# Kernel tuning notes

Measured on AMD Instinct MI355X. Metric: run time of the kernel, lower is better.

The kernel has to match this reference:

```python
import math
import jax
import jax.numpy as jnp
from jax import lax

D_MODEL = 1024
BATCH = 1
SEQ = 16384
DEPTH = 2
DEC_BATCH = 32
DEC_SEQ = 1
PAST_LEN = 16384

N_EVEN = (DEPTH + 1) // 2
N_ODD = DEPTH // 2
S5_WIDTH = D_MODEL // 2
S5_GROUP = 16
S5_GROUPS = S5_WIDTH // S5_GROUP
S5_STATE = 64
SGU_WIDTH = D_MODEL // 2
SGU_HEADS = 4
SGU_HEAD_DIM = SGU_WIDTH // SGU_HEADS
CHUNK = 128
EVEN_IN = S5_WIDTH + 2 * SGU_WIDTH
HEAD_DIM = 64
N_HEADS = D_MODEL // HEAD_DIM
ROT_DIM = HEAD_DIM // 4
ROPE_THETA = 500000.0
DIL_BRANCHES = ((128, 1), (512, 4), (2048, 16))
BAND = 128
WIN_MAX = 2048
D_FF = ((8 * D_MODEL // 3 + 127) // 128) * 128
CONV_W = 3
EPS = 1e-6
NEG_INF = -1e30


def rms_norm(x, g):
    x32 = x.astype(jnp.float32)
    y = x32 * lax.rsqrt(jnp.mean(x32 * x32, axis=-1, keepdims=True) + EPS)
    return (y * g.astype(jnp.float32)).astype(x.dtype)


def ada_modulation(c, w, b):
    mod = jax.nn.silu(c) @ w + b
    return jnp.split(mod[:, None, :], 6, axis=-1)


def partial_rope(x, pos):
    half = ROT_DIM // 2
    inv = jnp.power(ROPE_THETA, -jnp.arange(half, dtype=jnp.float32) * 2.0 / ROT_DIM)
    ang = pos.astype(jnp.float32)[:, None] * inv[None, :]
    cos = jnp.cos(ang)[None, :, None, :]
    sin = jnp.sin(ang)[None, :, None, :]
    x32 = x.astype(jnp.float32)
    x1 = x32[..., :half]
    x2 = x32[..., half:ROT_DIM]
    out = jnp.concatenate([x1 * cos - x2 * sin, x1 * sin + x2 * cos, x32[..., ROT_DIM:]], axis=-1)
    return out.astype(x.dtype)


def s5_mixer(xa, h0_re, h0_im, lam_re, lam_im, log_dt, b_re, b_im, c_re, c_im, d_skip, w_glu, b_glu):
    f32 = jnp.float32
    bsz, L, _ = xa.shape
    u = xa.astype(f32).reshape(bsz, L, S5_GROUPS, S5_GROUP)
    dt = jnp.exp(log_dt.astype(f32))[:, None]
    lr = lam_re.astype(f32)
    li = lam_im.astype(f32)
    mag = jnp.exp(lr * dt)
    ar = mag * jnp.cos(li * dt)
    ai = mag * jnp.sin(li * dt)
    den = lr * lr + li * li
    fr = ((ar - 1.0) * lr + ai * li) / den
    fi = (ai * lr - (ar - 1.0) * li) / den
    br = b_re.astype(f32)
    bi = b_im.astype(f32)
    bbr = fr[..., None] * br - fi[..., None] * bi
    bbi = fr[..., None] * bi + fi[..., None] * br
    ur = jnp.einsum('blgp,gnp->blgn', u, bbr)
    ui = jnp.einsum('blgp,gnp->blgn', u, bbi)
    h0r = h0_re.astype(f32)
    h0i = h0_im.astype(f32)
    ur = ur.at[:, 0].add(ar * h0r - ai * h0i)
    ui = ui.at[:, 0].add(ar * h0i + ai * h0r)

    def combine(e1, e2):
        a1r, a1i, b1r, b1i = e1
        a2r, a2i, b2r, b2i = e2
        return (a2r * a1r - a2i * a1i, a2r * a1i + a2i * a1r,
                a2r * b1r - a2i * b1i + b2r, a2r * b1i + a2i * b1r + b2i)

    _, _, hr, hi = lax.associative_scan(
        combine, (jnp.broadcast_to(ar, ur.shape), jnp.broadcast_to(ai, ur.shape), ur, ui), axis=1)
    y = (jnp.einsum('blgn,gpn->blgp', hr, c_re.astype(f32))
         - jnp.einsum('blgn,gpn->blgp', hi, c_im.astype(f32))
         + d_skip.astype(f32).reshape(S5_GROUPS, S5_GROUP) * u)
    y = jax.nn.gelu(y.reshape(bsz, L, S5_WIDTH))
    out = y * jax.nn.sigmoid(y @ w_glu.astype(f32) + b_glu.astype(f32))
    return out.astype(xa.dtype), hr[:, -1].astype(h0_re.dtype), hi[:, -1].astype(h0_im.dtype)


def sgu_mixer(u, v, ln_g, ln_b, w_s, b_s):
    bsz, L, _ = v.shape
    v32 = v.astype(jnp.float32)
    mu = jnp.mean(v32, axis=-1, keepdims=True)
    var = jnp.mean(jnp.square(v32 - mu), axis=-1, keepdims=True)
    vn = ((v32 - mu) * lax.rsqrt(var + EPS) * ln_g.astype(jnp.float32) + ln_b.astype(jnp.float32)).astype(v.dtype)
    Lp = -(-L // CHUNK) * CHUNK
    vc = jnp.pad(vn, ((0, 0), (0, Lp - L), (0, 0))).reshape(bsz, Lp // CHUNK, CHUNK, SGU_HEADS, SGU_HEAD_DIM)
    causal = jnp.tril(jnp.ones((CHUNK, CHUNK), dtype=w_s.dtype))
    s = jnp.einsum('hij,bcjhe->bcihe', w_s * causal[None], vc) + b_s.T[None, None, :, :, None]
    s = s.reshape(bsz, Lp, SGU_WIDTH)[:, :L]
    return u * s, vn


def dilated_band(q, k, v, d):
    f32 = jnp.float32
    bsz, L, H, E = q.shape
    span = BAND * d
    Lp = -(-L // span) * span
    nb = Lp // span

    def to_sub(t):
        t = jnp.pad(t.astype(f32), ((0, 0), (0, Lp - L), (0, 0), (0, 0)))
        t = t.reshape(bsz, Lp // d, d, H, E).transpose(0, 2, 1, 3, 4)
        return t.reshape(bsz, d, nb, BAND, H, E)

    def with_prev(t):
        prev = jnp.concatenate([jnp.zeros_like(t[:, :, :1]), t[:, :, :-1]], axis=2)
        return jnp.concatenate([prev, t], axis=3)

    qb = to_sub(q)
    kk = with_prev(to_sub(k))
    vv = with_prev(to_sub(v))
    s = jnp.einsum('brnqhe,brnkhe->brnhqk', qb, kk) * (HEAD_DIM ** -0.5)
    i = jnp.arange(BAND)[:, None]
    j = jnp.arange(2 * BAND)[None, :]
    band = (j >= i) & (j <= i + BAND)
    mask = band[None] & ((jnp.arange(nb)[:, None, None] > 0) | (j >= BAND)[None])
    s = jnp.where(mask[None, None, :, None], s, NEG_INF)
    m = jnp.max(s, axis=-1)
    p = jnp.exp(s - m[..., None])
    den = jnp.sum(p, axis=-1)
    m = m.transpose(0, 1, 2, 4, 3)
    den = den.transpose(0, 1, 2, 4, 3)
    o = jnp.einsum('brnhqk,brnkhe->brnqhe', p, vv) / den[..., None]

    def from_sub(t):
        t = t.reshape((bsz, d, Lp // d) + t.shape[4:])
        t = jnp.moveaxis(t, 1, 2)
        t = t.reshape((bsz, Lp) + t.shape[3:])
        return t[:, :L]

    return from_sub(o), from_sub(m), from_sub(den)


def dilated_gather(q, k_all, v_all, window, d, n_past):
    f32 = jnp.float32
    Lq = q.shape[1]
    n_k = window // d + 1
    idx = n_past + jnp.arange(Lq)[:, None] - d * jnp.arange(n_k)[None, :]
    valid = idx >= 0
    idx = jnp.maximum(idx, 0)
    kg = k_all[:, idx].astype(f32)
    vg = v_all[:, idx].astype(f32)
    s = jnp.einsum('bqhe,bqkhe->bqhk', q.astype(f32), kg) * (HEAD_DIM ** -0.5)
    s = jnp.where(valid[None, :, None, :], s, NEG_INF)
    m = jnp.max(s, axis=-1)
    p = jnp.exp(s - m[..., None])
    den = jnp.sum(p, axis=-1)
    o = jnp.einsum('bqhk,bqkhe->bqhe', p, vg) / den[..., None]
    return o, m, den


def merge_branches(parts):
    o = jnp.stack([pt[0] for pt in parts])
    m = jnp.stack([pt[1] for pt in parts])
    den = jnp.stack([pt[2] for pt in parts])
    w = den * jnp.exp(m - jnp.max(m, axis=0, keepdims=True))
    return jnp.sum(w[..., None] * o, axis=0) / jnp.sum(w, axis=0)[..., None]


def conv_ffn(h, buf, w_up, conv_w, conv_b, w_down):
    L = h.shape[1]
    up = h @ w_up
    a = up[..., :D_FF]
    g = up[..., D_FF:]
    xa = jnp.concatenate([buf.astype(a.dtype), a], axis=1)
    y = conv_b
    for tap in range(CONV_W):
        y = y + conv_w[tap] * xa[:, tap:tap + L]
    out = (jax.nn.gelu(y) * g) @ w_down
    return out, xa[:, L:]


def trunk(x, c, is_prompt, s5_re0, s5_im0, ck, cv, conv0, p):
    bsz, L, _ = x.shape
    pos = jnp.arange(L, dtype=jnp.int32) + (0 if is_prompt else PAST_LEN)
    s5r, s5i, vrows, ks, vs, convs = [], [], [], [], [], []
    for layer in range(DEPTH):
        sh1, sc1, g1, sh2, sc2, g2 = ada_modulation(c, p['ada_w'][layer], p['ada_b'][layer])
        h = rms_norm(x, p['norm_g'][layer, 0]) * (1 + sc1) + sh1
        if layer % 2 == 0:
            e = layer // 2
            proj = h @ p['ev_w_in'][e]
            xa = proj[..., :S5_WIDTH]
            u = jax.nn.gelu(proj[..., S5_WIDTH:S5_WIDTH + SGU_WIDTH])
            v = jax.nn.gelu(proj[..., S5_WIDTH + SGU_WIDTH:])
            a_out, hr, hi = s5_mixer(xa, s5_re0[e], s5_im0[e], p['s5_lam_re'][e], p['s5_lam_im'][e],
                                     p['s5_log_dt'][e], p['s5_b_re'][e], p['s5_b_im'][e], p['s5_c_re'][e],
                                     p['s5_c_im'][e], p['s5_d'][e], p['s5_w_glu'][e], p['s5_b_glu'][e])
            b_out, vn = sgu_mixer(u, v, p['sg_ln_g'][e], p['sg_ln_b'][e], p['sg_w'][e], p['sg_b'][e])
            mix = jnp.concatenate([a_out, b_out], axis=-1) @ p['ev_w_out'][e]
            s5r.append(hr)
            s5i.append(hi)
            vrows.append(vn)
        else:
            o_i = layer // 2
            qkv = (h @ p['od_w_qkv'][o_i]).reshape(bsz, L, 3, N_HEADS, HEAD_DIM)
            q = partial_rope(qkv[:, :, 0], pos)
            k = partial_rope(qkv[:, :, 1], pos)
            v = qkv[:, :, 2]
            if is_prompt:
                parts = [dilated_band(q, k, v, d) for (_, d) in DIL_BRANCHES]
                keep = min(WIN_MAX, L)
                ks.append(k[:, L - keep:])
                vs.append(v[:, L - keep:])
            else:
                n_past = ck.shape[2]
                k_all = jnp.concatenate([ck[o_i].astype(k.dtype), k], axis=1)
                v_all = jnp.concatenate([cv[o_i].astype(v.dtype), v], axis=1)
                parts = [dilated_gather(q, k_all, v_all, w, d, n_past) for (w, d) in DIL_BRANCHES]
                ks.append(k)
                vs.append(v)
            att = merge_branches(parts).astype(x.dtype)
            mix = att.reshape(bsz, L, N_HEADS * HEAD_DIM) @ p['od_w_o'][o_i]
        x = x + g1 * mix
        h = rms_norm(x, p['norm_g'][layer, 1]) * (1 + sc2) + sh2
        ff, buf = conv_ffn(h, conv0[layer], p['ffn_w_up'][layer], p['ffn_conv_w'][layer],
                           p['ffn_conv_b'][layer], p['ffn_w_down'][layer])
# ... rest of the reference not shown
```

## Files before the change

kernel.hip:

```cpp
#include <hip/hip_runtime.h>
#include <hip/hip_cooperative_groups.h>
#include <cstdio>
#include <cstdint>
namespace pg8 {
#define PG8_LAS __attribute__((address_space(3)))
typedef unsigned short bf16_t;
typedef short bf16x8 __attribute__((ext_vector_type(8)));
typedef float f32x4 __attribute__((ext_vector_type(4)));
typedef unsigned u32x4 __attribute__((ext_vector_type(4)));
constexpr int BM = 256, BK = 64, HALF = 128, HTB = HALF * BK * 2  , STAGE_BYTES = 8 * HTB, NXCD = 8, WGM = 8;

__host__ __device__ __forceinline__ int lds_byte(int r, int c) { const int st = (r >> 4) * 2 + (c >> 5), rr = r & 15, cc = c & 31, ob = rr * 64 + cc * 2; return st * 1024 + (ob ^ (((ob >> 9) & 1) << 5)); }
__host__ __device__ __forceinline__ void stage_rc(int b, int& R, int& C) { const int st = b / 1024, sb = b % 1024, swz = sb ^ (((sb >> 9) & 1) << 5); R = (st >> 1) * 16 + swz / 64; C = (st & 1) * 32 + (swz % 64) / 2; }
__host__ __device__ __forceinline__ int perm32(int rho) { const int n = rho >> 4, i = rho & 15; return 8 * (i >> 2) + 4 * n + (i & 3); }

struct Unit { int pm, pn; };
struct Gemm { const bf16_t* A; const bf16_t* Bt; int M, N, K; };

struct StaticOrder {
    int nM, nN, nwg, G, c;
    __host__ __device__ void init(int M, int N, int G_, int c_) { nM = M / BM; nN = N / BM; nwg = nM * nN; G = G_; c = c_; }
    __host__ __device__ bool next(int i, Unit& u) const {
        const long L = (long)i * G + c; if (L >= nwg) return false;
        int wgid = (int)L; { const int q = nwg / NXCD, r = nwg % NXCD, xcd = wgid % NXCD, off = wgid / NXCD; wgid = (xcd < r ? xcd * (q + 1) : r * (q + 1) + (xcd - r) * q) + off; }
// ... 56 lines not shown
};
struct EpiResid {
    static constexpr bool PERM = false, AFTER_DRAIN = false;
    float* X; const float* gate; int gstride; int lp; int mvalid;
    __device__ __forceinline__ void operator()(const f32x4 (&acc)[2][2][4][2], const Unit& u, int wr, int wc, int fr, int fq) const {
        const int row0 = u.pm * BM + wr * 64 + fr, col0 = u.pn * BM + wc * 32 + 4 * fq;
#pragma unroll
        for (int ai = 0; ai < 2; ++ai)
#pragma unroll
            for (int m = 0; m < 4; ++m) { const int r = row0 + ai * HALF + m * 16;
                if (r < mvalid) { const int mrow = r < lp ? 0 : (r - lp + 1); const float* gp = gate + (size_t)mrow * gstride; float* xp = X + (size_t)r * 1024;
#pragma unroll
                    for (int bj = 0; bj < 2; ++bj)
#pragma unroll
                        for (int n = 0; n < 2; ++n) { const int c = col0 + bj * HALF + n * 16; const f32x4 g = *(const f32x4*)(gp + c); f32x4 x = *(const f32x4*)(xp + c); x = x + g * acc[ai][bj][m][n]; *(f32x4*)(xp + c) = x; } } }
    }
};
template <class Epi, class Sched, bool ALIGN_EPI = false, bool SP2 = false>
__device__ __forceinline__ void gemm_phase(PG8_LAS unsigned char* lds, const Gemm g, const Sched& S, const Epi& E) {
    const int tid = threadIdx.x, wid = __builtin_amdgcn_readfirstlane(tid >> 6), lane = tid & 63, wr = wid >> 2, wc = wid & 3, fr = lane & 15, fq = lane >> 4;
    const int K = g.K, nt = K / BK;
    unsigned voffA[2], voffB[2];
#pragma unroll
    for (int i = 0; i < 2; ++i) { int R, C; stage_rc(tid * 16 + i * 8192, R, C); const int Rb = Epi::PERM ? ((R & ~31) + perm32(R & 31)) : R;
        voffA[i] = (unsigned)(R * K + C) * 2u; voffB[i] = (unsigned)(Rb * K + C) * 2u; }
    const size_t kstep = (size_t)(BK * 2);
    const size_t hstep = (size_t)HALF * K * 2;
    const size_t tstep = 2 * hstep;
    const unsigned ldsw = (unsigned)wid * 1024u;
    const int aoff = lds_byte(wr * 64 + fr, fq * 8), boff = lds_byte(wc * 32 + fr, fq * 8);
// ... 114 lines not shown
typedef short s16x4v __attribute__((ext_vector_type(4)));

constexpr int DM = 1024, LP = 16384, NS = 32, MV = LP + NS, MT = 16640;
constexpr int EIN = 1536, DFF = 2816, UPN = 5632, QKVN = 3072;
constexpr int NG = 32, NST = 64;
constexpr int CH = 128, NCH = LP / CH;
constexpr int MODROW = 6144, MODL = 33 * MODROW;
constexpr float EPS = 1e-6f;

enum { I_XP = 0, I_XS, I_CP, I_CS, I_S5RE, I_S5IM, I_CK, I_CV, I_CONV, I_ADAW, I_ADAB, I_NORMG, I_FING, I_WIN, I_WOUT, I_LAMRE, I_LAMIM, I_LOGDT, I_BRE, I_BIM, I_CRE, I_CIM,
       I_S5D, I_WGLU, I_BGLU, I_LNG, I_LNB, I_SGW, I_SGB, I_WQKV, I_WO, I_WUP, I_CONVW, I_CONVB, I_WDN, N_IN };
constexpr size_t O_YP = 0, O_YS = 16777216, O_S5RP = 16809984, O_S5IP = 16812032, O_S5RS = 16814080, O_S5IS = 16879616, O_SGUV = 16945152, O_KP = 16961536, O_VP = 19058688,
                 O_KS = 21155840, O_VS = 21188608, O_CONVP = 21221376, O_CONVS = 21232640, O_TOTAL = 21593088;
constexpr size_t MiB = 1u << 20;
constexpr size_t WS_CTL = 0, WS_WIN = 1 * MiB, WS_WGLU = 4 * MiB, WS_WOUT = 5 * MiB, WS_WQKV = 7 * MiB, WS_WO = 13 * MiB, WS_WUP0 = 15 * MiB, WS_WUP1 = 26 * MiB, WS_WDN0 = 37 * MiB,
                 WS_WDN1 = 43 * MiB, WS_MOD = 49 * MiB, WS_S5A = 51 * MiB, WS_S5BB = 52 * MiB, WS_KTAB = 53 * MiB, WS_ETAB = 54 * MiB, WS_G1 = 56 * MiB, WS_X = 64 * MiB, WS_H = 130 * MiB, WS_PROJ = 164 * MiB,
                 WS_Y = 214 * MiB, WS_MIX = 232 * MiB, WS_UP = 266 * MiB, WS_ACT = 446 * MiB, WS_QKV = 537 * MiB, WS_ATT = 636 * MiB, WS_SBUF = 670 * MiB, WS_HCAT = 686 * MiB, WS_END = 694 * MiB;
constexpr int LDS_BYTES = 147456;
constexpr int NPHASE = 22;

struct Params { const float* in[N_IN]; float* out; unsigned char* ws; int ph_lo, ph_hi; };

__device__ __forceinline__ unsigned f2bf(float f) { unsigned u = __builtin_bit_cast(unsigned, f); return (u + 0x7fffu + ((u >> 16) & 1u)) >> 16; }
__device__ __forceinline__ unsigned pk2(float lo, float hi) { return f2bf(lo) | (f2bf(hi) << 16); }
__device__ __forceinline__ float bflo(unsigned w) { return __uint_as_float(w << 16); }
__device__ __forceinline__ float bfhi(unsigned w) { return __uint_as_float(w & 0xffff0000u); }
__device__ __forceinline__ void unpack8(const u32x4 w, float (&f)[8]) { f[0] = bflo(w.x); f[1] = bfhi(w.x); f[2] = bflo(w.y); f[3] = bfhi(w.y); f[4] = bflo(w.z); f[5] = bfhi(w.z); f[6] = bflo(w.w); f[7] = bfhi(w.w); }
__device__ __forceinline__ float wave_sum(float v) {
#pragma unroll
    for (int o = 1; o < 64; o <<= 1) v += __shfl_xor(v, o);
    return v;
// ... 3 lines not shown
    for (int o = 1; o < 64; o <<= 1) v = fmaxf(v, __shfl_xor(v, o));
    return v;
}
__device__ __forceinline__ void sincos_red(float ang, float& s, float& c) {
    const double a = (double)ang; const double n = __builtin_rint(a * 0.15915494309189535); const float r = (float)(a - n * 6.283185307179586);
    s = __sinf(r); c = __cosf(r);
}
__device__ __forceinline__ float gelu_t(float x) { return pg8::gelu_tanh(x); }

__device__ __forceinline__ void s5_disc(const Params& P, int chn, float& ar, float& ai, float& fr, float& fi) {
    const float dt = expf(P.in[I_LOGDT][chn >> 6]), lr = P.in[I_LAMRE][chn], li = P.in[I_LAMIM][chn];
    const float mag = expf(lr * dt); float sn, cs; sincos_red(li * dt, sn, cs);
    ar = mag * cs; ai = mag * sn; const float den = lr * lr + li * li;
    fr = ((ar - 1.0f) * lr + ai * li) / den; fi = (ai * lr - (ar - 1.0f) * li) / den;
}
__device__ __forceinline__ void transpose_item(const float* W, int K, int N, bf16* WT, LAS float* scr, int item, int lane) {
    const int nblk = N / 32, kb = item / nblk, nb = item % nblk, k0 = 64 * kb, n0 = 32 * nb;
    float tv[32];
#pragma unroll
    for (int i = 0; i < 32; ++i) tv[i] = W[(size_t)(k0 + 2 * i + (lane >> 5)) * N + n0 + (lane & 31)];
#pragma unroll
    for (int i = 0; i < 32; ++i) scr[(2 * i + (lane >> 5)) * 33 + (lane & 31)] = tv[i];
    asm volatile("s_waitcnt lgkmcnt(0)" ::: "memory");
    const int c = lane & 7;
#pragma unroll
    for (int j = 0; j < 4; ++j) { const int n = (lane >> 3) + 8 * j; const LAS float* s = scr + (8 * c) * 33 + n;
        u32x4 o; o.x = pk2(s[0 * 33], s[1 * 33]); o.y = pk2(s[2 * 33], s[3 * 33]); o.z = pk2(s[4 * 33], s[5 * 33]); o.w = pk2(s[6 * 33], s[7 * 33]);
        *(u32x4*)(WT + (size_t)(n0 + n) * K + k0 + 8 * c) = o; }
    asm volatile("s_waitcnt lgkmcnt(0)" ::: "memory");
}
__device__ __forceinline__ void phase_prep(const Params& P, LAS unsigned char* lds, int tid, int lane, int wave) {
    unsigned char* ws = P.ws;
    {
        LAS float* scr = (LAS float*)(lds + wave * 16384);
        const int gw = blockIdx.x * 8 + wave, NGW = gridDim.x * 8;
        constexpr int I_IN = 16 * 48, I_GLU = 8 * 16, I_OUT = 16 * 32, I_QKV = 16 * 96, I_O = 16 * 32, I_UP = 16 * 176, I_DN = 44 * 32;
        constexpr int NITEMS = I_IN + I_GLU + I_OUT + I_QKV + I_O + 2 * I_UP + 2 * I_DN;
        for (int it = gw; it < NITEMS; it += NGW) {
            int r = it;
            if (r < I_IN) { transpose_item(P.in[I_WIN], 1024, EIN, (bf16*)(ws + WS_WIN), scr, r, lane); continue; } r -= I_IN;
            if (r < I_GLU) { transpose_item(P.in[I_WGLU], 512, 512, (bf16*)(ws + WS_WGLU), scr, r, lane); continue; } r -= I_GLU;
            if (r < I_OUT) { transpose_item(P.in[I_WOUT], 1024, 1024, (bf16*)(ws + WS_WOUT), scr, r, lane); continue; } r -= I_OUT;
            if (r < I_QKV) { transpose_item(P.in[I_WQKV], 1024, QKVN, (bf16*)(ws + WS_WQKV), scr, r, lane); continue; } r -= I_QKV;
            if (r < I_O) { transpose_item(P.in[I_WO], 1024, 1024, (bf16*)(ws + WS_WO), scr, r, lane); continue; } r -= I_O;
            if (r < I_UP) { transpose_item(P.in[I_WUP], 1024, UPN, (bf16*)(ws + WS_WUP0), scr, r, lane); continue; } r -= I_UP;
            if (r < I_UP) { transpose_item(P.in[I_WUP] + (size_t)1024 * UPN, 1024, UPN, (bf16*)(ws + WS_WUP1), scr, r, lane); continue; } r -= I_UP;
            if (r < I_DN) { transpose_item(P.in[I_WDN], DFF, 1024, (bf16*)(ws + WS_WDN0), scr, r, lane); continue; } r -= I_DN;
            transpose_item(P.in[I_WDN] + (size_t)DFF * 1024, DFF, 1024, (bf16*)(ws + WS_WDN1), scr, r, lane);
        }
    }
    __syncthreads();
    for (int unit = blockIdx.x; unit < 196 + 192; unit += gridDim.x) {
        if (unit < 192) {
            const int layer = unit / 96, col0 = (unit % 96) * 64;
            LAS float* sc = (LAS float*)lds;
            for (int idx = tid; idx < 33 * 1024; idx += 512) { const int row = idx >> 10, k = idx & 1023; const float c = row == 0 ? P.in[I_CP][k] : P.in[I_CS][(row - 1) * 1024 + k]; sc[idx] = c / (1.0f + __expf(-c)); }
            __syncthreads();
            float acc[33];
#pragma unroll
            for (int r = 0; r < 33; ++r) acc[r] = 0.f;
            const float* W = P.in[I_ADAW] + (size_t)layer * 1024 * MODROW + col0 + lane;
// ... 274 lines not shown
#pragma unroll
    for (int p = 0; p < 16; ++p) { br += BB[p] * u[p]; bi += BB[16 + p] * u[p]; }
    const float h0r = P.in[I_S5RE][(size_t)b * 2048 + chn], h0i = P.in[I_S5IM][(size_t)b * 2048 + chn];
    const float hr = ar * h0r - ai * h0i + br, hi = ar * h0i + ai * h0r + bi;
    P.out[O_S5RS + (size_t)b * 2048 + chn] = hr; P.out[O_S5IS + (size_t)b * 2048 + chn] = hi;
    float ymine = 0.f;
#pragma unroll
    for (int p = 0; p < 16; ++p) { const float v = P.in[I_CRE][(size_t)(g * 16 + p) * 64 + lane] * hr - P.in[I_CIM][(size_t)(g * 16 + p) * 64 + lane] * hi; const float s = wave_sum(v); if (lane == p) ymine = s + P.in[I_S5D][g * 16 + p] * u[p]; }
    if (lane < 16) Y[row * 512 + g * 16 + lane] = (bf16)f2bf(gelu_t(ymine));
}

__device__ __forceinline__ void phase_conv(const Params& P, int layer, int tid) {
    const bf16* UP = (const bf16*)(P.ws + WS_UP); bf16* ACT = (bf16*)(P.ws + WS_ACT);
    const float* cw = P.in[I_CONVW] + (size_t)layer * 3 * DFF; const float* cb = P.in[I_CONVB] + (size_t)layer * DFF;
    const float* st = P.in[I_CONV] + (size_t)layer * NS * 2 * DFF;
    constexpr int NSEG = DFF / 8, RB = 8;
    const long total = (long)(LP / RB) * NSEG;
    for (long it = (long)blockIdx.x * 512 + tid; it < total; it += (long)gridDim.x * 512) {
        const int r0 = (int)(it / NSEG) * RB, c0 = (int)(it % NSEG) * 8;
        float w0[8], w1[8], w2[8], bb[8];
#pragma unroll
        for (int k = 0; k < 8; k += 4) { const f32x4 a = *(const f32x4*)(cw + c0 + k), b = *(const f32x4*)(cw + DFF + c0 + k), c = *(const f32x4*)(cw + 2 * DFF + c0 + k), d = *(const f32x4*)(cb + c0 + k);
#pragma unroll
            for (int e = 0; e < 4; ++e) { w0[k + e] = a[e]; w1[k + e] = b[e]; w2[k + e] = c[e]; bb[k + e] = d[e]; } }
        float am2[8], am1[8];
        if (r0 >= 2) { unpack8(*(const u32x4*)(UP + (size_t)(r0 - 2) * UPN + c0), am2); unpack8(*(const u32x4*)(UP + (size_t)(r0 - 1) * UPN + c0), am1); }
        else {
#pragma unroll
            for (int k = 0; k < 8; ++k) { am2[k] = 0.f; am1[k] = 0.f; } }
#pragma unroll
        for (int rr = 0; rr < RB; ++rr) { const int r = r0 + rr; float a0[8], gg[8], o[8];
            unpack8(*(const u32x4*)(UP + (size_t)r * UPN + c0), a0); unpack8(*(const u32x4*)(UP + (size_t)r * UPN + DFF + c0), gg);
#pragma unroll
            for (int k = 0; k < 8; ++k) { const float y = bb[k] + w0[k] * am2[k] + w1[k] * am1[k] + w2[k] * a0[k]; o[k] = gelu_t(y) * gg[k]; }
            u32x4 ow; ow.x = pg8::cvt_pk_bf16(o[0], o[1]); ow.y = pg8::cvt_pk_bf16(o[2], o[3]); ow.z = pg8::cvt_pk_bf16(o[4], o[5]); ow.w = pg8::cvt_pk_bf16(o[6], o[7]);
            *(u32x4*)(ACT + (size_t)r * DFF + c0) = ow;
            if (r >= LP - 2) { float* op = P.out + O_CONVP + ((size_t)layer * 2 + (r - (LP - 2))) * DFF + c0;
#pragma unroll
                for (int k = 0; k < 8; ++k) op[k] = a0[k]; }
#pragma unroll
            for (int k = 0; k < 8; ++k) { am2[k] = am1[k]; am1[k] = a0[k]; } }
    }
    for (int it = blockIdx.x * 512 + tid; it < NS * NSEG; it += gridDim.x * 512) {
        const int b = it / NSEG, c0 = (it % NSEG) * 8, r = LP + b; float a0[8], gg[8], o[8];
        unpack8(*(const u32x4*)(UP + (size_t)r * UPN + c0), a0); unpack8(*(const u32x4*)(UP + (size_t)r * UPN + DFF + c0), gg);
        float* op = P.out + O_CONVS + (((size_t)layer * NS + b) * 2) * DFF + c0;
#pragma unroll
        for (int k = 0; k < 8; ++k) { const float a2 = st[((size_t)b * 2 + 0) * DFF + c0 + k], a1 = st[((size_t)b * 2 + 1) * DFF + c0 + k];
            const float y = cb[c0 + k] + cw[c0 + k] * a2 + cw[DFF + c0 + k] * a1 + cw[2 * DFF + c0 + k] * a0[k]; o[k] = gelu_t(y) * gg[k]; op[k] = a1; op[DFF + k] = a0[k]; }
        u32x4 ow; ow.x = pg8::cvt_pk_bf16(o[0], o[1]); ow.y = pg8::cvt_pk_bf16(o[2], o[3]); ow.z = pg8::cvt_pk_bf16(o[4], o[5]); ow.w = pg8::cvt_pk_bf16(o[6], o[7]);
        *(u32x4*)(ACT + (size_t)r * DFF + c0) = ow;
    }
}

__device__ __forceinline__ void phase_rope(const Params& P, int tid) {
    bf16* QKV = (bf16*)(P.ws + WS_QKV);
    const float inv[8] = {1.0f, 0.1939227432012558f, 0.03760603070259094f, 0.007292664609849453f, 0.0014142135623842478f, 0.00027424818836152554f, 5.318296098266728e-05f, 1.0313386155758053e-05f};
    const long total = (long)MV * 16;
// ... 208 lines not shown
        const float v2 = attn_sample_row(CV, VN, b, h, part + 4 * (jj + 2))[lane], v3 = attn_sample_row(CV, VN, b, h, part + 4 * (jj + 3))[lane];
        o0 += pw[jj] * v0; o1 += pw[jj + 1] * v1; o2 += pw[jj + 2] * v2; o3 += pw[jj + 3] * v3; }
    if (nk == 97) o0 += pw[96] * attn_sample_row(CV, VN, b, h, part + 4 * 96)[lane];
    po[wave * 64 + lane] = (o0 + o1) + (o2 + o3); if (lane == 0) { pm[wave] = mx; pl[wave] = ls; }
    __syncthreads();
    if (part == 0) { const int w0 = wave; float M = fmaxf(fmaxf(pm[w0], pm[w0 + 1]), fmaxf(pm[w0 + 2], pm[w0 + 3])); float L = 0.f, o = 0.f;
#pragma unroll
        for (int k = 0; k < 4; ++k) { const float f = __expf(pm[w0 + k] - M); L += f * pl[w0 + k]; o += f * po[(w0 + k) * 64 + lane]; }
        ATT[row * 1024 + h * 64 + lane] = (bf16)f2bf(o / L); }
    __syncthreads();
}

typedef float f32x16 __attribute__((ext_vector_type(16)));
struct SEpiStore { bf16* O; int ldc; int gelu_from;
    __device__ __forceinline__ void apply(int b, int c, float v) const { O[(size_t)(LP + b) * ldc + c] = (bf16)f2bf(c >= gelu_from ? gelu_t(v) : v); } };
struct SEpiGlu { bf16* O; int ldc; const bf16* Y; int ldy; const float* bias;
    __device__ __forceinline__ void apply(int b, int c, float v) const { const float y = pg8::bf2f(Y[(size_t)(LP + b) * ldy + c]); O[(size_t)(LP + b) * ldc + c] = (bf16)f2bf(y * pg8::sigmoidf_(v + bias[c])); } };
struct SEpiResid { float* X; const float* gate; int gstride;
    __device__ __forceinline__ void apply(int b, int c, float v) const { float* xp = X + (size_t)(LP + b) * 1024 + c; *xp = *xp + gate[(size_t)(b + 1) * gstride + c] * v; } };
template <class Epi> __device__ __forceinline__ void sample_gemm_units(LAS unsigned char* lds, const bf16* A, int lda, const bf16* Bt, int N, int K, const Epi& E, int tid, int lane, int wave, int G, int bx) {
    const int nun = N / 32, r = lane & 31, hh = lane >> 5, kw = K / 8;
    for (int su = G - 1 - bx; su < nun; su += G) {
        const int n0 = su * 32;
        f32x16 acc;
#pragma unroll
        for (int e = 0; e < 16; ++e) acc[e] = 0.f;
        const bf16* ap = A + (size_t)(LP + r) * lda + wave * kw + 8 * hh;
        const bf16* bp = Bt + (size_t)(n0 + r) * K + wave * kw + 8 * hh;
#pragma unroll 4
        for (int ks = 0; ks < kw / 16; ++ks) { const bf16x8v a = *(const bf16x8v*)(ap + 16 * ks), b = *(const bf16x8v*)(bp + 16 * ks); acc = __builtin_amdgcn_mfma_f32_32x32x16_bf16(a, b, acc, 0, 0, 0); }
// ... 112 lines not shown
        const int NSGU = NCH * 4, NG1 = NG * 64 / 8, NS5S = NS * NG / 8, NU = NSGU + 1 + NG1 + NS5S;
        for (int u = bx; u < NU; u += G) {
            if (u < NSGU) sgu_unit(P, lds, u >> 2, u & 3, tid, lane, wave);
            else if (u == NSGU) sgu_sample(P, lane, wave);
            else if (u < NSGU + 1 + NG1) { const int wu = (u - NSGU - 1) * 8 + wave; s5_gemm1_unit(P, wu >> 6, wu & 63, lane); }
            else { const int wu = (u - NSGU - 1 - NG1) * 8 + wave; s5_sample_unit(P, wu >> 5, wu & 31, lane); }
        }
    } SEAM(3);
    if (IN(4)) REPLOOP(4) { for (int u = bx; u < NG * 8; u += G) s5_scan_unit(P, lds, u >> 3, u & 7, tid, lane, wave); } SEAM(4);
    if (IN(5)) REPLOOP(5) { for (int wu = bx * 8 + wave; wu < NG * 64; wu += G * 8) s5_gemm3_unit(P, wu >> 6, wu & 63, lane); } SEAM(5);
    if (IN(6)) REPLOOP(6) { pg8::EpiGlu E{(bf16*)(ws + WS_MIX), 1024, (const bf16*)(ws + WS_Y), 512, P.in[I_BGLU]}; GEMM_PHASE(pg8::EpiGlu, WS_Y, WS_WGLU, LP, 512, 512, E);
        SEpiGlu SE{(bf16*)(ws + WS_MIX), 1024, (const bf16*)(ws + WS_Y), 512, P.in[I_BGLU]}; sample_gemm_units(lds, (const bf16*)(ws + WS_Y), 512, (const bf16*)(ws + WS_WGLU), 512, 512, SE, tid, lane, wave, G, bx); } SEAM(6);
    if (IN(7)) REPLOOP(7) { pg8::EpiResid E{(float*)(ws + WS_X), (const float*)(ws + WS_MOD) + 2 * 1024, MODROW, LP, MV}; GEMM_PHASE(pg8::EpiResid, WS_MIX, WS_WOUT, LP, 1024, 1024, E);
        SEpiResid SE{(float*)(ws + WS_X), (const float*)(ws + WS_MOD) + 2 * 1024, MODROW}; sample_gemm_units(lds, (const bf16*)(ws + WS_MIX), 1024, (const bf16*)(ws + WS_WOUT), 1024, 1024, SE, tid, lane, wave, G, bx); } SEAM(7);
    if (IN(8)) REPLOOP(8) { phase_norm<false>(P, 0, 1, lane, wave); } SEAM(8);
    if (IN(9)) REPLOOP(9) { pg8::EpiStore E{(bf16*)(ws + WS_UP), UPN, 1 << 30}; GEMM_PHASE(pg8::EpiStore, WS_H, WS_WUP0, LP, UPN, 1024, E);
        SEpiStore SE{(bf16*)(ws + WS_UP), UPN, 1 << 30}; sample_gemm_units(lds, (const bf16*)(ws + WS_H), 1024, (const bf16*)(ws + WS_WUP0), UPN, 1024, SE, tid, lane, wave, G, bx); } SEAM(9);
    if (IN(10)) REPLOOP(10) { phase_conv(P, 0, tid); } SEAM(10);
    if (IN(11)) REPLOOP(11) { pg8::EpiResid E{(float*)(ws + WS_X), (const float*)(ws + WS_MOD) + 5 * 1024, MODROW, LP, MV}; GEMM_PHASE(pg8::EpiResid, WS_ACT, WS_WDN0, LP, 1024, DFF, E);
        SEpiResid SE{(float*)(ws + WS_X), (const float*)(ws + WS_MOD) + 5 * 1024, MODROW}; sample_gemm_units(lds, (const bf16*)(ws + WS_ACT), DFF, (const bf16*)(ws + WS_WDN0), 1024, DFF, SE, tid, lane, wave, G, bx); } SEAM(11);
    if (IN(12)) REPLOOP(12) { phase_norm<false>(P, 1, 0, lane, wave); } SEAM(12);
    if (IN(13)) REPLOOP(13) { pg8::EpiStore E{(bf16*)(ws + WS_QKV), QKVN, 1 << 30}; GEMM_PHASE(pg8::EpiStore, WS_H, WS_WQKV, LP, QKVN, 1024, E);
        SEpiStore SE{(bf16*)(ws + WS_QKV), QKVN, 1 << 30}; sample_gemm_units(lds, (const bf16*)(ws + WS_H), 1024, (const bf16*)(ws + WS_WQKV), QKVN, 1024, SE, tid, lane, wave, G, bx); } SEAM(13);
    if (IN(14)) REPLOOP(14) { phase_rope(P, tid); } SEAM(14);
    if (IN(15)) REPLOOP(15) {
        const int NPU = 16 * (LP / 256), NSU = NS * 16 / 2;
        for (int u = bx; u < NSU; u += G) attn_sample_unit(P, lds, u, lane, wave);
        for (int u = bx; u < NPU; u += G) { int hh, tb; if ((G & 7) == 0 && NPU % G == 0) { const int x = u & 7, li = (u % G) >> 3, rho = u / G, per = G >> 3;
                const int idx = rho * per + li; hh = 2 * x + (idx & 1); tb = idx >> 1; } else { hh = u & 15; tb = u >> 4; }
            attn_prompt_unit(P, lds, hh, tb, tid, lane, wave); }
    } SEAM(15);
    if (IN(16)) REPLOOP(16) { pg8::EpiResid E{(float*)(ws + WS_X), (const float*)(ws + WS_MOD) + MODL + 2 * 1024, MODROW, LP, MV}; GEMM_PHASE(pg8::EpiResid, WS_ATT, WS_WO, LP, 1024, 1024, E);
        SEpiResid SE{(float*)(ws + WS_X), (const float*)(ws + WS_MOD) + MODL + 2 * 1024, MODROW}; sample_gemm_units(lds, (const bf16*)(ws + WS_ATT), 1024, (const bf16*)(ws + WS_WO), 1024, 1024, SE, tid, lane, wave, G, bx); } SEAM(16);
    if (IN(17)) REPLOOP(17) { phase_norm<false>(P, 1, 1, lane, wave); } SEAM(17);
    if (IN(18)) REPLOOP(18) { pg8::EpiStore E{(bf16*)(ws + WS_UP), UPN, 1 << 30}; GEMM_PHASE(pg8::EpiStore, WS_H, WS_WUP1, LP, UPN, 1024, E);
        SEpiStore SE{(bf16*)(ws + WS_UP), UPN, 1 << 30}; sample_gemm_units(lds, (const bf16*)(ws + WS_H), 1024, (const bf16*)(ws + WS_WUP1), UPN, 1024, SE, tid, lane, wave, G, bx); } SEAM(18);
    if (IN(19)) REPLOOP(19) { phase_conv(P, 1, tid); } SEAM(19);
    if (IN(20)) REPLOOP(20) { pg8::EpiResid E{(float*)(ws + WS_X), (const float*)(ws + WS_MOD) + MODL + 5 * 1024, MODROW, LP, MV}; GEMM_PHASE(pg8::EpiResid, WS_ACT, WS_WDN1, LP, 1024, DFF, E);
        SEpiResid SE{(float*)(ws + WS_X), (const float*)(ws + WS_MOD) + MODL + 5 * 1024, MODROW}; sample_gemm_units(lds, (const bf16*)(ws + WS_ACT), DFF, (const bf16*)(ws + WS_WDN1), 1024, DFF, SE, tid, lane, wave, G, bx); } SEAM(20);
    if (IN(21)) REPLOOP(21) { phase_final_norm(P, lane, wave); }
#undef IN
#undef SEAM
#undef GEMM_PHASE
}

#ifndef N_LAUNCH_MODE
#define N_LAUNCH_MODE 1
#endif
extern "C" void kernel_launch(void* const* d_in, const int* in_sizes, int n_in, void* d_out, int out_size, void* d_ws, size_t ws_size, hipStream_t stream) {
    static int grid = 0;
    if (grid == 0) {
// ... 23 lines not shown
```

Before: 1.753 ms.

## Fuse causal depthwise conv and GELU gating into FFN up-projection GEMM epilogue

The FFN up-projection weights are reordered at prep time so that each 256-column GEMM tile holds 128 conv channels next to their matching 128 gate channels. The GEMM epilogue now applies the width-3 causal conv, GELU and gating directly and writes the bf16 activation. Neighbouring rows come from DPP lane rotates and an LDS exchange between waves. This removes the separate conv phase's round trip through the large UP buffer. In exchange it needs head/tail fixup buffers for tile-boundary rows, a small follow-up fixup pass, an extra barrier in the epilogue, and heavier epilogue register pressure.

```diff
diff --git a/kernel.hip b/kernel.hip
--- a/kernel.hip
+++ b/kernel.hip
@@ -94,6 +94,60 @@
                     for (int bj = 0; bj < 2; ++bj)
 #pragma unroll
                         for (int n = 0; n < 2; ++n) { const int c = col0 + bj * HALF + n * 16; const f32x4 g = *(const f32x4*)(gp + c); f32x4 x = *(const f32x4*)(xp + c); x = x + g * acc[ai][bj][m][n]; *(f32x4*)(xp + c) = x; } } }
+    }
+};
+
+__device__ __forceinline__ float dpp_ror1(float x) { return __builtin_bit_cast(float, __builtin_amdgcn_update_dpp(0, __builtin_bit_cast(int, x), 0x121, 0xf, 0xf, true)); }
+__device__ __forceinline__ float dpp_ror2(float x) { return __builtin_bit_cast(float, __builtin_amdgcn_update_dpp(0, __builtin_bit_cast(int, x), 0x122, 0xf, 0xf, true)); }
+struct EpiUpConv {
+    static constexpr bool PERM = true, AFTER_DRAIN = false;
+    bf16_t* ACT; int ldc; const float* cw; const float* cb; int dff; float* HEAD; float* TAIL; PG8_LAS float* xch;
+    __device__ __forceinline__ void operator()(const f32x4 (&acc)[2][2][4][2], const Unit& u, int wr, int wc, int fr, int fq) const {
+        const int ch0 = u.pn * HALF + wc * 32 + 8 * fq;
+        if (fr >= 14) {
+#pragma unroll
+            for (int ai = 0; ai < 2; ++ai)
+#pragma unroll
+                for (int n = 0; n < 2; ++n) *(PG8_LAS f32x4*)(xch + (((ai * 2 + wr) * 4 + wc) * 2 + (fr - 14)) * 32 + fq * 8 + 4 * n) = acc[ai][0][3][n];
+        }
+        asm volatile("s_waitcnt lgkmcnt(0)" ::: "memory"); __builtin_amdgcn_s_barrier(); asm volatile("" ::: "memory");
+        float w0[8], w1[8], w2[8], bb[8];
+#pragma unroll
+        for (int n = 0; n < 2; ++n) { const f32x4 a = *(const f32x4*)(cw + ch0 + 4 * n), b = *(const f32x4*)(cw + dff + ch0 + 4 * n), c = *(const f32x4*)(cw + 2 * dff + ch0 + 4 * n), d = *(const f32x4*)(cb + ch0 + 4 * n);
+#pragma unroll
+            for (int e = 0; e < 4; ++e) { w0[4 * n + e] = a[e]; w1[4 * n + e] = b[e]; w2[4 * n + e] = c[e]; bb[4 * n + e] = d[e]; } }
+#pragma unroll
+        for (int ai = 0; ai < 2; ++ai) {
+            float p1[8], p2[8];
+            if (ai == 0 && wr == 0) {
+#pragma unroll
+                for (int k = 0; k < 8; ++k) { p1[k] = 0.f; p2[k] = 0.f; }
+            } else { const int pai = wr == 1 ? ai : ai - 1, pwr = wr ^ 1; const PG8_LAS float* xp = xch + (((pai * 2 + pwr) * 4 + wc) * 2) * 32 + fq * 8;
+#pragma unroll
+                for (int n = 0; n < 2; ++n) { const f32x4 l14 = *(const PG8_LAS f32x4*)(xp + 4 * n), l15 = *(const PG8_LAS f32x4*)(xp + 32 + 4 * n);
+#pragma unroll
+                    for (int e = 0; e < 4; ++e) { p1[4 * n + e] = l15[e]; p2[4 * n + e] = fr == 0 ? l14[e] : l15[e]; } } }
+#pragma unroll
+            for (int m = 0; m < 4; ++m) { const int r = u.pm * BM + ai * HALF + wr * 64 + m * 16 + fr;
+                float a[8], g[8], o[8];
+#pragma unroll
+                for (int n = 0; n < 2; ++n)
+#pragma unroll
+                    for (int e = 0; e < 4; ++e) { a[4 * n + e] = acc[ai][0][m][n][e]; g[4 * n + e] = acc[ai][1][m][n][e]; }
+#pragma unroll
+                for (int k = 0; k < 8; ++k) { const float x1 = dpp_ror1(a[k]), x2 = dpp_ror2(a[k]); const float pr1 = fr >= 1 ? x1 : p1[k], pr2 = fr >= 2 ? x2 : p2[k];
+                    const float y = bb[k] + w0[k] * pr2 + w1[k] * pr1 + w2[k] * a[k]; o[k] = gelu_tanh(y) * g[k]; p1[k] = x1; p2[k] = x2; }
+                const bool head = (ai == 0 && wr == 0 && m == 0 && fr < 2 && u.pm > 0);
+                if (!head) { u32x4 w; w.x = cvt_pk_bf16(o[0], o[1]); w.y = cvt_pk_bf16(o[2], o[3]); w.z = cvt_pk_bf16(o[4], o[5]); w.w = cvt_pk_bf16(o[6], o[7]);
+                    *(u32x4*)(ACT + (size_t)r * ldc + ch0) = w; }
+                else { float* hp = HEAD + ((size_t)(u.pm * 2 + fr) * 2) * dff + ch0;
+#pragma unroll
+                    for (int n = 0; n < 2; ++n) { *(f32x4*)(hp + 4 * n) = acc[ai][0][m][n]; *(f32x4*)(hp + dff + 4 * n) = acc[ai][1][m][n]; } }
+                if (ai == 1 && wr == 1 && m == 3 && fr >= 14) { float* tp = TAIL + (size_t)(u.pm * 2 + fr - 14) * dff + ch0;
+#pragma unroll
+                    for (int n = 0; n < 2; ++n) *(f32x4*)(tp + 4 * n) = acc[ai][0][m][n]; }
+            }
+        }
     }
 };
 template <class Epi, class Sched, bool ALIGN_EPI = false, bool SP2 = false>
@@ -238,7 +292,7 @@
                  O_KS = 21155840, O_VS = 21188608, O_CONVP = 21221376, O_CONVS = 21232640, O_TOTAL = 21593088;
 constexpr size_t MiB = 1u << 20;
 constexpr size_t WS_CTL = 0, WS_WIN = 1 * MiB, WS_WGLU = 4 * MiB, WS_WOUT = 5 * MiB, WS_WQKV = 7 * MiB, WS_WO = 13 * MiB, WS_WUP0 = 15 * MiB, WS_WUP1 = 26 * MiB, WS_WDN0 = 37 * MiB,
-                 WS_WDN1 = 43 * MiB, WS_MOD = 49 * MiB, WS_S5A = 51 * MiB, WS_S5BB = 52 * MiB, WS_KTAB = 53 * MiB, WS_ETAB = 54 * MiB, WS_G1 = 56 * MiB, WS_X = 64 * MiB, WS_H = 130 * MiB, WS_PROJ = 164 * MiB,
+                 WS_WDN1 = 43 * MiB, WS_MOD = 49 * MiB, WS_S5A = 51 * MiB, WS_S5BB = 52 * MiB, WS_KTAB = 53 * MiB, WS_ETAB = 54 * MiB, WS_G1 = 56 * MiB, WS_HEAD = 58 * MiB, WS_TAIL = 61 * MiB, WS_X = 64 * MiB, WS_H = 130 * MiB, WS_PROJ = 164 * MiB,
                  WS_Y = 214 * MiB, WS_MIX = 232 * MiB, WS_UP = 266 * MiB, WS_ACT = 446 * MiB, WS_QKV = 537 * MiB, WS_ATT = 636 * MiB, WS_SBUF = 670 * MiB, WS_HCAT = 686 * MiB, WS_END = 694 * MiB;
 constexpr int LDS_BYTES = 147456;
 constexpr int NPHASE = 22;
@@ -272,8 +326,9 @@
     ar = mag * cs; ai = mag * sn; const float den = lr * lr + li * li;
     fr = ((ar - 1.0f) * lr + ai * li) / den; fi = (ai * lr - (ar - 1.0f) * li) / den;
 }
-__device__ __forceinline__ void transpose_item(const float* W, int K, int N, bf16* WT, LAS float* scr, int item, int lane) {
+template <bool UPMAP = false> __device__ __forceinline__ void transpose_item(const float* W, int K, int N, bf16* WT, LAS float* scr, int item, int lane) {
     const int nblk = N / 32, kb = item / nblk, nb = item % nblk, k0 = 64 * kb, n0 = 32 * nb;
+    const int nd0 = UPMAP ? (n0 < DFF ? 256 * (n0 / 128) + n0 % 128 : 256 * ((n0 - DFF) / 128) + 128 + (n0 - DFF) % 128) : n0;
     float tv[32];
 #pragma unroll
     for (int i = 0; i < 32; ++i) tv[i] = W[(size_t)(k0 + 2 * i + (lane >> 5)) * N + n0 + (lane & 31)];
@@ -284,7 +339,7 @@
 #pragma unroll
     for (int j = 0; j < 4; ++j) { const int n = (lane >> 3) + 8 * j; const LAS float* s = scr + (8 * c) * 33 + n;
         u32x4 o; o.x = pk2(s[0 * 33], s[1 * 33]); o.y = pk2(s[2 * 33], s[3 * 33]); o.z = pk2(s[4 * 33], s[5 * 33]); o.w = pk2(s[6 * 33], s[7 * 33]);
-        *(u32x4*)(WT + (size_t)(n0 + n) * K + k0 + 8 * c) = o; }
+        *(u32x4*)(WT + (size_t)(nd0 + n) * K + k0 + 8 * c) = o; }
     asm volatile("s_waitcnt lgkmcnt(0)" ::: "memory");
 }
 __device__ __forceinline__ void phase_prep(const Params& P, LAS unsigned char* lds, int tid, int lane, int wave) {
@@ -301,8 +356,8 @@
             if (r < I_OUT) { transpose_item(P.in[I_WOUT], 1024, 1024, (bf16*)(ws + WS_WOUT), scr, r, lane); continue; } r -= I_OUT;
             if (r < I_QKV) { transpose_item(P.in[I_WQKV], 1024, QKVN, (bf16*)(ws + WS_WQKV), scr, r, lane); continue; } r -= I_QKV;
             if (r < I_O) { transpose_item(P.in[I_WO], 1024, 1024, (bf16*)(ws + WS_WO), scr, r, lane); continue; } r -= I_O;
-            if (r < I_UP) { transpose_item(P.in[I_WUP], 1024, UPN, (bf16*)(ws + WS_WUP0), scr, r, lane); continue; } r -= I_UP;
-            if (r < I_UP) { transpose_item(P.in[I_WUP] + (size_t)1024 * UPN, 1024, UPN, (bf16*)(ws + WS_WUP1), scr, r, lane); continue; } r -= I_UP;
+            if (r < I_UP) { transpose_item<true>(P.in[I_WUP], 1024, UPN, (bf16*)(ws + WS_WUP0), scr, r, lane); continue; } r -= I_UP;
+            if (r < I_UP) { transpose_item<true>(P.in[I_WUP] + (size_t)1024 * UPN, 1024, UPN, (bf16*)(ws + WS_WUP1), scr, r, lane); continue; } r -= I_UP;
             if (r < I_DN) { transpose_item(P.in[I_WDN], DFF, 1024, (bf16*)(ws + WS_WDN0), scr, r, lane); continue; } r -= I_DN;
             transpose_item(P.in[I_WDN] + (size_t)DFF * 1024, DFF, 1024, (bf16*)(ws + WS_WDN1), scr, r, lane);
         }
@@ -607,34 +662,24 @@
     const bf16* UP = (const bf16*)(P.ws + WS_UP); bf16* ACT = (bf16*)(P.ws + WS_ACT);
     const float* cw = P.in[I_CONVW] + (size_t)layer * 3 * DFF; const float* cb = P.in[I_CONVB] + (size_t)layer * DFF;
     const float* st = P.in[I_CONV] + (size_t)layer * NS * 2 * DFF;
-    constexpr int NSEG = DFF / 8, RB = 8;
-    const long total = (long)(LP / RB) * NSEG;
-    for (long it = (long)blockIdx.x * 512 + tid; it < total; it += (long)gridDim.x * 512) {
-        const int r0 = (int)(it / NSEG) * RB, c0 = (int)(it % NSEG) * 8;
-        float w0[8], w1[8], w2[8], bb[8];
-#pragma unroll
-        for (int k = 0; k < 8; k += 4) { const f32x4 a = *(const f32x4*)(cw + c0 + k), b = *(const f32x4*)(cw + DFF + c0 + k), c = *(const f32x4*)(cw + 2 * DFF + c0 + k), d = *(const f32x4*)(cb + c0 + k);
-#pragma unroll
-            for (int e = 0; e < 4; ++e) { w0[k + e] = a[e]; w1[k + e] = b[e]; w2[k + e] = c[e]; bb[k + e] = d[e]; } }
-        float am2[8], am1[8];
-        if (r0 >= 2) { unpack8(*(const u32x4*)(UP + (size_t)(r0 - 2) * UPN + c0), am2); unpack8(*(const u32x4*)(UP + (size_t)(r0 - 1) * UPN + c0), am1); }
-        else {
-#pragma unroll
-            for (int k = 0; k < 8; ++k) { am2[k] = 0.f; am1[k] = 0.f; } }
-#pragma unroll
-        for (int rr = 0; rr < RB; ++rr) { const int r = r0 + rr; float a0[8], gg[8], o[8];
-            unpack8(*(const u32x4*)(UP + (size_t)r * UPN + c0), a0); unpack8(*(const u32x4*)(UP + (size_t)r * UPN + DFF + c0), gg);
-#pragma unroll
-            for (int k = 0; k < 8; ++k) { const float y = bb[k] + w0[k] * am2[k] + w1[k] * am1[k] + w2[k] * a0[k]; o[k] = gelu_t(y) * gg[k]; }
-            u32x4 ow; ow.x = pg8::cvt_pk_bf16(o[0], o[1]); ow.y = pg8::cvt_pk_bf16(o[2], o[3]); ow.z = pg8::cvt_pk_bf16(o[4], o[5]); ow.w = pg8::cvt_pk_bf16(o[6], o[7]);
-            *(u32x4*)(ACT + (size_t)r * DFF + c0) = ow;
-            if (r >= LP - 2) { float* op = P.out + O_CONVP + ((size_t)layer * 2 + (r - (LP - 2))) * DFF + c0;
-#pragma unroll
-                for (int k = 0; k < 8; ++k) op[k] = a0[k]; }
-#pragma unroll
-            for (int k = 0; k < 8; ++k) { am2[k] = am1[k]; am1[k] = a0[k]; } }
-    }
-    for (int it = blockIdx.x * 512 + tid; it < NS * NSEG; it += gridDim.x * 512) {
+    const float* HEAD = (const float*)(P.ws + WS_HEAD); const float* TAIL = (const float*)(P.ws + WS_TAIL);
+    constexpr int NSEG = DFF / 8;
+    const int gt = blockIdx.x * 512 + tid, GT = gridDim.x * 512;
+    for (int it = gt; it < 63 * 2 * (DFF / 4); it += GT) {
+        const int c0 = (it % (DFF / 4)) * 4, fr = (it / (DFF / 4)) & 1, pm = 1 + it / (2 * (DFF / 4));
+        const f32x4 a0 = *(const f32x4*)(HEAD + ((size_t)(pm * 2 + fr) * 2) * DFF + c0), gg = *(const f32x4*)(HEAD + ((size_t)(pm * 2 + fr) * 2 + 1) * DFF + c0);
+        const f32x4 t0 = *(const f32x4*)(TAIL + (size_t)((pm - 1) * 2) * DFF + c0), t1 = *(const f32x4*)(TAIL + (size_t)((pm - 1) * 2 + 1) * DFF + c0);
+        const f32x4 h0 = *(const f32x4*)(HEAD + ((size_t)(pm * 2) * 2) * DFF + c0);
+        const f32x4 a1 = fr == 1 ? h0 : t1, a2 = fr == 1 ? t1 : t0;
+        const f32x4 w0 = *(const f32x4*)(cw + c0), w1 = *(const f32x4*)(cw + DFF + c0), w2 = *(const f32x4*)(cw + 2 * DFF + c0), bb = *(const f32x4*)(cb + c0);
+        float o[4];
+#pragma unroll
+        for (int e = 0; e < 4; ++e) o[e] = gelu_t(bb[e] + w0[e] * a2[e] + w1[e] * a1[e] + w2[e] * a0[e]) * gg[e];
+        *(u32x2*)(ACT + (size_t)(256 * pm + fr) * DFF + c0) = (u32x2){pg8::cvt_pk_bf16(o[0], o[1]), pg8::cvt_pk_bf16(o[2], o[3])};
+    }
+    for (int it = gt; it < 2 * (DFF / 4); it += GT) { const int c0 = (it % (DFF / 4)) * 4, rr = it / (DFF / 4);
+        *(f32x4*)(P.out + O_CONVP + ((size_t)layer * 2 + rr) * DFF + c0) = *(const f32x4*)(TAIL + (size_t)(63 * 2 + rr) * DFF + c0); }
+    for (int it = gt; it < NS * NSEG; it += GT) {
         const int b = it / NSEG, c0 = (it % NSEG) * 8, r = LP + b; float a0[8], gg[8], o[8];
         unpack8(*(const u32x4*)(UP + (size_t)r * UPN + c0), a0); unpack8(*(const u32x4*)(UP + (size_t)r * UPN + DFF + c0), gg);
         float* op = P.out + O_CONVS + (((size_t)layer * NS + b) * 2) * DFF + c0;
@@ -873,6 +918,8 @@
 typedef float f32x16 __attribute__((ext_vector_type(16)));
 struct SEpiStore { bf16* O; int ldc; int gelu_from;
     __device__ __forceinline__ void apply(int b, int c, float v) const { O[(size_t)(LP + b) * ldc + c] = (bf16)f2bf(c >= gelu_from ? gelu_t(v) : v); } };
+struct SEpiUp { bf16* O; int ldc;
+    __device__ __forceinline__ void apply(int b, int c, float v) const { const int t = c >> 8, x = c & 255; const int cs = x < 128 ? 128 * t + x : DFF + 128 * t + x - 128; O[(size_t)(LP + b) * ldc + cs] = (bf16)f2bf(v); } };
 struct SEpiGlu { bf16* O; int ldc; const bf16* Y; int ldy; const float* bias;
     __device__ __forceinline__ void apply(int b, int c, float v) const { const float y = pg8::bf2f(Y[(size_t)(LP + b) * ldy + c]); O[(size_t)(LP + b) * ldc + c] = (bf16)f2bf(y * pg8::sigmoidf_(v + bias[c])); } };
 struct SEpiResid { float* X; const float* gate; int gstride;
@@ -1015,8 +1062,9 @@
     if (IN(7)) REPLOOP(7) { pg8::EpiResid E{(float*)(ws + WS_X), (const float*)(ws + WS_MOD) + 2 * 1024, MODROW, LP, MV}; GEMM_PHASE(pg8::EpiResid, WS_MIX, WS_WOUT, LP, 1024, 1024, E);
         SEpiResid SE{(float*)(ws + WS_X), (const float*)(ws + WS_MOD) + 2 * 1024, MODROW}; sample_gemm_units(lds, (const bf16*)(ws + WS_MIX), 1024, (const bf16*)(ws + WS_WOUT), 1024, 1024, SE, tid, lane, wave, G, bx); } SEAM(7);
     if (IN(8)) REPLOOP(8) { phase_norm<false>(P, 0, 1, lane, wave); } SEAM(8);
-    if (IN(9)) REPLOOP(9) { pg8::EpiStore E{(bf16*)(ws + WS_UP), UPN, 1 << 30}; GEMM_PHASE(pg8::EpiStore, WS_H, WS_WUP0, LP, UPN, 1024, E);
-        SEpiStore SE{(bf16*)(ws + WS_UP), UPN, 1 << 30}; sample_gemm_units(lds, (const bf16*)(ws + WS_H), 1024, (const bf16*)(ws + WS_WUP0), UPN, 1024, SE, tid, lane, wave, G, bx); } SEAM(9);
+    if (IN(9)) REPLOOP(9) { pg8::EpiUpConv E{(bf16*)(ws + WS_ACT), DFF, P.in[I_CONVW] + (size_t)0 * 3 * DFF, P.in[I_CONVB] + (size_t)0 * DFF, DFF, (float*)(ws + WS_HEAD), (float*)(ws + WS_TAIL), (LAS float*)(lds + 131072)};
+        GEMM_PHASE(pg8::EpiUpConv, WS_H, WS_WUP0, LP, UPN, 1024, E);
+        SEpiUp SE{(bf16*)(ws + WS_UP), UPN}; sample_gemm_units(lds, (const bf16*)(ws + WS_H), 1024, (const bf16*)(ws + WS_WUP0), UPN, 1024, SE, tid, lane, wave, G, bx); } SEAM(9);
     if (IN(10)) REPLOOP(10) { phase_conv(P, 0, tid); } SEAM(10);
     if (IN(11)) REPLOOP(11) { pg8::EpiResid E{(float*)(ws + WS_X), (const float*)(ws + WS_MOD) + 5 * 1024, MODROW, LP, MV}; GEMM_PHASE(pg8::EpiResid, WS_ACT, WS_WDN0, LP, 1024, DFF, E);
         SEpiResid SE{(float*)(ws + WS_X), (const float*)(ws + WS_MOD) + 5 * 1024, MODROW}; sample_gemm_units(lds, (const bf16*)(ws + WS_ACT), DFF, (const bf16*)(ws + WS_WDN0), 1024, DFF, SE, tid, lane, wave, G, bx); } SEAM(11);
@@ -1034,8 +1082,9 @@
     if (IN(16)) REPLOOP(16) { pg8::EpiResid E{(float*)(ws + WS_X), (const float*)(ws + WS_MOD) + MODL + 2 * 1024, MODROW, LP, MV}; GEMM_PHASE(pg8::EpiResid, WS_ATT, WS_WO, LP, 1024, 1024, E);
         SEpiResid SE{(float*)(ws + WS_X), (const float*)(ws + WS_MOD) + MODL + 2 * 1024, MODROW}; sample_gemm_units(lds, (const bf16*)(ws + WS_ATT), 1024, (const bf16*)(ws + WS_WO), 1024, 1024, SE, tid, lane, wave, G, bx); } SEAM(16);
     if (IN(17)) REPLOOP(17) { phase_norm<false>(P, 1, 1, lane, wave); } SEAM(17);
-    if (IN(18)) REPLOOP(18) { pg8::EpiStore E{(bf16*)(ws + WS_UP), UPN, 1 << 30}; GEMM_PHASE(pg8::EpiStore, WS_H, WS_WUP1, LP, UPN, 1024, E);
-        SEpiStore SE{(bf16*)(ws + WS_UP), UPN, 1 << 30}; sample_gemm_units(lds, (const bf16*)(ws + WS_H), 1024, (const bf16*)(ws + WS_WUP1), UPN, 1024, SE, tid, lane, wave, G, bx); } SEAM(18);
+    if (IN(18)) REPLOOP(18) { pg8::EpiUpConv E{(bf16*)(ws + WS_ACT), DFF, P.in[I_CONVW] + (size_t)1 * 3 * DFF, P.in[I_CONVB] + (size_t)1 * DFF, DFF, (float*)(ws + WS_HEAD), (float*)(ws + WS_TAIL), (LAS float*)(lds + 131072)};
+        GEMM_PHASE(pg8::EpiUpConv, WS_H, WS_WUP1, LP, UPN, 1024, E);
+        SEpiUp SE{(bf16*)(ws + WS_UP), UPN}; sample_gemm_units(lds, (const bf16*)(ws + WS_H), 1024, (const bf16*)(ws + WS_WUP1), UPN, 1024, SE, tid, lane, wave, G, bx); } SEAM(18);
     if (IN(19)) REPLOOP(19) { phase_conv(P, 1, tid); } SEAM(19);
     if (IN(20)) REPLOOP(20) { pg8::EpiResid E{(float*)(ws + WS_X), (const float*)(ws + WS_MOD) + MODL + 5 * 1024, MODROW, LP, MV}; GEMM_PHASE(pg8::EpiResid, WS_ACT, WS_WDN1, LP, 1024, DFF, E);
         SEpiResid SE{(float*)(ws + WS_X), (const float*)(ws + WS_MOD) + MODL + 5 * 1024, MODROW}; sample_gemm_units(lds, (const bf16*)(ws + WS_ACT), DFF, (const bf16*)(ws + WS_WDN1), 1024, DFF, SE, tid, lane, wave, G, bx); } SEAM(20);
```

Result: faster. 1.656 ms (-5.6%).
